# Kernel optimization log

Measured on AMD Instinct MI355X. Metric: run time of the kernel, lower is better.

The kernel has to match this reference:

```python
import math
import jax
import jax.numpy as jnp
from jax import lax

D_MODEL = 1024
BATCH = 16
SEQ = 2048
DEPTH = 4

GRID_W = 64
CTX_LEN = 256
N_MIXERS = 4
N_A = (DEPTH + 3) // N_MIXERS
N_B = (DEPTH + 2) // N_MIXERS
N_C = (DEPTH + 1) // N_MIXERS
N_D = DEPTH // N_MIXERS
EPS = 1e-6
ROPE_THETA = 10000.0
Q_BLOCK = 128

D_RNN = 1280
RG_BLOCKS = 8
RG_BW = D_RNN // RG_BLOCKS
RG_CONV = 4
RG_CONV_LEFT = 2
RG_C = 8.0

NA_HEADS = 16
NA_DH = D_MODEL // NA_HEADS
NA_KR = 8
NA_KC = 16

GQA_HEADS = 16
GQA_KV = 4
GQA_GROUP = GQA_HEADS // GQA_KV
GQA_DH = D_MODEL // GQA_HEADS

DIFF_HEADS = 8
DIFF_DH = D_MODEL // (2 * DIFF_HEADS)

D_FF = 2816
FFN_CONV = 3


def rmsnorm(x, g):
    xf = x.astype(jnp.float32)
    y = xf * lax.rsqrt(jnp.mean(xf * xf, axis=-1, keepdims=True) + EPS)
    return (y * g).astype(x.dtype)


def modulate(z, shift, scale):
    return z * (1.0 + scale) + shift


def dwconv(x, w, b, left):
    K, L = w.shape[0], x.shape[1]
    xp = jnp.pad(x, ((0, 0), (left, K - 1 - left), (0, 0)))
    y = b + w[0] * xp[:, 0:L]
    for k in range(1, K):
        y = y + w[k] * xp[:, k:k + L]
    return y


def axial_rope(L, dh):
    t = jnp.arange(L)
    row = (t // GRID_W).astype(jnp.float32)
    col = (t % GRID_W).astype(jnp.float32)
    n = dh // 4
    inv = ROPE_THETA ** (-jnp.arange(n, dtype=jnp.float32) / n)
    ang = jnp.concatenate([row[:, None] * inv, col[:, None] * inv], axis=-1)
    return jnp.cos(ang), jnp.sin(ang)


def apply_rope(x, cos, sin):
    x1, x2 = jnp.split(x, 2, axis=-1)
    return jnp.concatenate([x1 * cos - x2 * sin, x1 * sin + x2 * cos], axis=-1).astype(x.dtype)


def softmax_attend(q, k, v, scale):
    s = jnp.einsum('bkgqd,bksd->bkgqs', q, k).astype(jnp.float32) * scale
    p = jax.nn.softmax(s, axis=-1).astype(v.dtype)
    return jnp.einsum('bkgqs,bksd->bkgqd', p, v)


def over_query_blocks(fn, q, q_axis, out_axis):
    L = q.shape[q_axis]
    nb = L // Q_BLOCK
    qb = q.reshape(q.shape[:q_axis] + (nb, Q_BLOCK) + q.shape[q_axis + 1:])
    o = lax.map(fn, jnp.moveaxis(qb, q_axis, 0))
    o = jnp.moveaxis(o, 0, out_axis)
    return o.reshape(o.shape[:out_axis] + (L,) + o.shape[out_axis + 2:])


def block_diag_linear(x, w, b):
    xb = x.reshape(x.shape[:-1] + (RG_BLOCKS, RG_BW))
    return jnp.einsum('blnj,njk->blnk', xb, w).reshape(x.shape) + b


def rglru_coeffs(xr, wa, ba, wx, bx, lam):
    xf = xr.astype(jnp.float32)
    r = jax.nn.sigmoid(block_diag_linear(xf, wa, ba))
    i = jax.nn.sigmoid(block_diag_linear(xf, wx, bx))
    log_a = -RG_C * r * jax.nn.softplus(-lam.astype(jnp.float32))
    return jnp.exp(log_a), jnp.sqrt(-jnp.expm1(2.0 * log_a)) * (i * xf)


def linear_scan(a, b, h0, reverse):
    def combine(e1, e2):
        a1, b1 = e1
        a2, b2 = e2
        return a1 * a2, a2 * b1 + b2
    a_cum, h = lax.associative_scan(combine, (a, b), reverse=reverse, axis=1)
    return h if h0 is None else h + a_cum * h0[:, None]


def rglru_mixer(zl, zc, w_in, conv_w, conv_b, wa, ba, wx, bx, lam, w_out, need_ctx):
    def branches(z):
        g, xr = jnp.split(z @ w_in, 2, axis=-1)
        return jax.nn.gelu(g), dwconv(xr, conv_w, conv_b, RG_CONV_LEFT)
    gl, xl = branches(zl)
    gc, xc = branches(zc)
    lat_states, ctx_states = [], []
    for d in range(2):
        rev = d == 1
        a_c, b_c = rglru_coeffs(xc, wa[d], ba[d], wx[d], bx[d], lam[d])
        s_c = linear_scan(a_c, b_c, None, rev)
        h0 = s_c[:, 0] if rev else s_c[:, -1]
        a_l, b_l = rglru_coeffs(xl, wa[d], ba[d], wx[d], bx[d], lam[d])
        lat_states.append(linear_scan(a_l, b_l, h0, rev))
        ctx_states.append(s_c)
    y_lat = (gl * (lat_states[0] + lat_states[1])) @ w_out
    y_ctx = (gc * (ctx_states[0] + ctx_states[1])) @ w_out if need_ctx else None
    return y_lat, y_ctx


def na_mixer(zl, zc, w_in, rpb, w_out, need_ctx):
    B, S, _ = zl.shape
    rows = S // GRID_W
    kr = min(NA_KR, rows)
    scale = NA_DH ** -0.5

    def heads(z):
        q, k, v = jnp.split(z @ w_in, 3, axis=-1)
        sh = lambda t: t.reshape(z.shape[0], z.shape[1], NA_HEADS, NA_DH).transpose(0, 2, 1, 3)
        return sh(q), sh(k), sh(v)

    ql, kl, vl = heads(zl)
    qc, kc, vc = heads(zc)
    grid = lambda t: t.reshape(B, NA_HEADS, rows, GRID_W, NA_DH)
    qg, kg, vg = grid(ql), grid(kl), grid(vl)

    cols = jnp.arange(GRID_W)
    col_start = jnp.clip(cols - NA_KC // 2, 0, GRID_W - NA_KC)
    col_in = (cols[None, :] >= col_start[:, None]) & (cols[None, :] < col_start[:, None] + NA_KC)
    col_idx = jnp.clip(cols[None, :] - cols[:, None] + NA_KC - 1, 0, 2 * NA_KC - 2)
    row_start = jnp.clip(jnp.arange(rows) - kr // 2, 0, rows - kr)

    def row_block(r):
        rs = row_start[r]
        qb = lax.dynamic_index_in_dim(qg, r, axis=2, keepdims=False)
        kb = lax.dynamic_slice_in_dim(kg, rs, kr, axis=2)
        vb = lax.dynamic_slice_in_dim(vg, rs, kr, axis=2)
        dr = rs + jnp.arange(kr) - r + NA_KR - 1
        bias = rpb[:, dr][:, :, col_idx].transpose(0, 2, 1, 3)
        s = jnp.einsum('bhqd,bhrkd->bhqrk', qb, kb).astype(jnp.float32) * scale + bias
        s = jnp.where(col_in[:, None, :], s, -jnp.inf)
        s_ctx = jnp.einsum('bhqd,bhcd->bhqc', qb, kc).astype(jnp.float32) * scale
        p = jax.nn.softmax(jnp.concatenate([s.reshape(B, NA_HEADS, GRID_W, kr * GRID_W), s_ctx], axis=-1), axis=-1).astype(vb.dtype)
        p_lat = p[..., :kr * GRID_W].reshape(B, NA_HEADS, GRID_W, kr, GRID_W)
        return jnp.einsum('bhqrk,bhrkd->bhqd', p_lat, vb) + jnp.einsum('bhqc,bhcd->bhqd', p[..., kr * GRID_W:], vc)

    o = lax.map(row_block, jnp.arange(rows))
    y_lat = o.transpose(1, 0, 3, 2, 4).reshape(B, S, D_MODEL) @ w_out
    y_ctx = None
    if need_ctx:
        oc = softmax_attend(qc[:, :, None], kc, vc, scale)[:, :, 0]
        y_ctx = oc.transpose(0, 2, 1, 3).reshape(B, zc.shape[1], D_MODEL) @ w_out
    return y_lat, y_ctx


def gqa_mixer(zl, zc, w_in, q_norm, k_norm, w_out, need_ctx):
    scale = GQA_DH ** -0.5
    cos, sin = axial_rope(zl.shape[1], GQA_DH)

    def heads(z):
        B, L, _ = z.shape
        q, k, v = jnp.split(z @ w_in, [GQA_HEADS * GQA_DH, (GQA_HEADS + GQA_KV) * GQA_DH], axis=-1)
        q = rmsnorm(q.reshape(B, L, GQA_KV, GQA_GROUP, GQA_DH), q_norm).transpose(0, 2, 3, 1, 4)
        k = rmsnorm(k.reshape(B, L, GQA_KV, GQA_DH), k_norm).transpose(0, 2, 1, 3)
        v = v.reshape(B, L, GQA_KV, GQA_DH).transpose(0, 2, 1, 3)
        return q, k, v

    def merge(o):
        return o.transpose(0, 3, 1, 2, 4).reshape(o.shape[0], o.shape[3], D_MODEL) @ w_out

    ql, kl, vl = heads(zl)
    qc, kc, vc = heads(zc)
    ql, kl = apply_rope(ql, cos, sin), apply_rope(kl, cos, sin)
    k_all = jnp.concatenate([kl, kc], axis=2)
    v_all = jnp.concatenate([vl, vc], axis=2)
    ol = over_query_blocks(lambda qb: softmax_attend(qb, k_all, v_all, scale), ql, 3, 3)
    y_ctx = merge(softmax_attend(qc, kc, vc, scale)) if need_ctx else None
    return merge(ol), y_ctx


def diff_mixer(zl, zc, w_in, lq1, lk1, lq2, lk2, subln_g, w_out, lambda_init, need_ctx):
    scale = DIFF_DH ** -0.5
    cos, sin = axial_rope(zl.shape[1], DIFF_DH)
    f32 = jnp.float32
    lam = (jnp.exp(jnp.sum(lq1.astype(f32) * lk1.astype(f32)))
           - jnp.exp(jnp.sum(lq2.astype(f32) * lk2.astype(f32))) + lambda_init)

    def heads(z):
        B, L, _ = z.shape
        q, k, v = jnp.split(z @ w_in, 3, axis=-1)
        q = q.reshape(B, L, DIFF_HEADS, 2, DIFF_DH).transpose(0, 2, 3, 1, 4)
        k = k.reshape(B, L, DIFF_HEADS, 2, DIFF_DH).transpose(0, 2, 3, 1, 4)
        v = v.reshape(B, L, DIFF_HEADS, 2 * DIFF_DH).transpose(0, 2, 1, 3)
        return q, k, v

    def attend(q, k, v):
        s = jnp.einsum('bhiqd,bhikd->bhiqk', q, k).astype(f32) * scale
        p = jax.nn.softmax(s, axis=-1)
        a = (p[:, :, 0] - lam * p[:, :, 1]).astype(v.dtype)
        return jnp.einsum('bhqk,bhkd->bhqd', a, v)

    def merge(o):
        o = rmsnorm(o, subln_g) * (1.0 - lambda_init)
        return o.transpose(0, 2, 1, 3).reshape(o.shape[0], o.shape[2], D_MODEL) @ w_out

    ql, kl, vl = heads(zl)
    qc, kc, vc = heads(zc)
    ql, kl = apply_rope(ql, cos, sin), apply_rope(kl, cos, sin)
    k_all = jnp.concatenate([kl, kc], axis=3)
    v_all = jnp.concatenate([vl, vc], axis=2)
    ol = over_query_blocks(lambda qb: attend(qb, k_all, v_all), ql, 3, 2)
    y_ctx = merge(attend(qc, kc, vc)) if need_ctx else None
    return merge(ol), y_ctx


def conv_ffn(z, w_up, conv_w, conv_b, w_down):
    u = dwconv(z @ w_up, conv_w, conv_b, FFN_CONV // 2)
    g, v = jnp.split(u, 2, axis=-1)
    return (jax.nn.silu(g) * v) @ w_down


def setup_inputs(seed: int = 0) -> dict:
    key = jax.random.key(seed)
    ks = iter(jax.random.split(key, 40))
    f32 = jnp.float32
    D = D_MODEL

    def nrm(shape, scale):
        return jax.random.normal(next(ks), shape, f32) * scale

    def gain(shape):
        return 1.0 + nrm(shape, 0.05)

    u = jax.random.uniform(next(ks), (N_A, 2, D_RNN), f32, 0.9, 0.999)
    return {
        'x': nrm((BATCH, SEQ, D), 1.0),
        'c': nrm((BATCH, D), 1.0),
        'ctx': nrm((BATCH, CTX_LEN, D), 1.0),
        'c_ctx': nrm((D,), 1.0),
        'mod_w': nrm((DEPTH, D, 6 * D), 0.5 * D ** -0.5),
        'mod_b': nrm((DEPTH, 6 * D), 0.02),
        'norm1_g': gain((DEPTH, D)),
        'norm2_g': gain((DEPTH, D)),
        'rg_w_in': nrm((N_A, D, 2 * D_RNN), D ** -0.5),
        'rg_conv_w': nrm((N_A, RG_CONV, D_RNN), RG_CONV ** -0.5),
        'rg_conv_b': nrm((N_A, D_RNN), 0.02),
        'rg_wa': nrm((N_A, 2, RG_BLOCKS, RG_BW, RG_BW), RG_BW ** -0.5),
        'rg_ba': nrm((N_A, 2, D_RNN), 0.02),
        'rg_wx': nrm((N_A, 2, RG_BLOCKS, RG_BW, RG_BW), RG_BW ** -0.5),
        'rg_bx': nrm((N_A, 2, D_RNN), 0.02),
# ... rest of the reference not shown
```

## Files before the change

### kernel.hip

```cpp
#include <hip/hip_runtime.h>
#include <hip/hip_cooperative_groups.h>
#include <hip/hip_bf16.h>
#include <cmath>
#include <cstdio>
#include <cstdint>
namespace cg = cooperative_groups;
namespace pg8 {
#define PG8_LAS __attribute__((address_space(3)))
typedef unsigned short bf16_t;
typedef short bf16x8 __attribute__((ext_vector_type(8)));
typedef float f32x4 __attribute__((ext_vector_type(4)));
typedef unsigned u32x4 __attribute__((ext_vector_type(4)));
constexpr int BM = 256, BK = 64, HALF = 128, HTB = HALF * BK * 2  , STAGE_BYTES = 8 * HTB, NXCD = 8, WGM = 8;

__host__ __device__ __forceinline__ int lds_byte(int r, int c) { const int st = (r >> 4) * 2 + (c >> 5), rr = r & 15, cc = c & 31, ob = rr * 64 + cc * 2; return st * 1024 + (ob ^ (((ob >> 9) & 1) << 5)); }
__host__ __device__ __forceinline__ void stage_rc(int b, int& R, int& C) { const int st = b / 1024, sb = b % 1024, swz = sb ^ (((sb >> 9) & 1) << 5); R = (st >> 1) * 16 + swz / 64; C = (st & 1) * 32 + (swz % 64) / 2; }
__host__ __device__ __forceinline__ int perm32(int rho) { const int n = rho >> 4, i = rho & 15; return 8 * (i >> 2) + 4 * n + (i & 3); }

struct Unit { int pm, pn; };
struct Gemm { const bf16_t* A; const bf16_t* Bt; int M, N, K, lda, ldb, kdiv, kmul; };

struct StaticOrder {
    int nM, nN, nwg, G, c;
    __host__ __device__ void init(int M, int N, int G_, int c_) { nM = M / BM; nN = N / BM; nwg = nM * nN; G = G_; c = c_; }
// ... 305 lines not shown
namespace attn_body {
using bf16=__hip_bfloat16;
using bf16x8=__attribute__((ext_vector_type(8)))short;
using s16x4=__attribute__((ext_vector_type(4)))short;
using f32x16=__attribute__((ext_vector_type(16)))float;
using u32x4=__attribute__((ext_vector_type(4)))unsigned;
constexpr int D=64;
constexpr int NW=8,QBLK=32,QB=QBLK*NW,KVBLK=64;
__device__ __forceinline__ int crow(int r,int hi){return (r&3)+8*(r>>2)+4*hi;}
#define SBAR() __builtin_amdgcn_sched_barrier(0)
__device__ __forceinline__ void cmask(f32x16&p0,f32x16&p1,int jb,int qrel,int hi){
  const float NEG=-INFINITY; int kb=64*jb+4*hi;
  #pragma unroll
  for(int r=0;r<16;++r){int kv=kb+(r&3)+8*(r>>2); if(kv>qrel)p0[r]=NEG; if(kv+32>qrel)p1[r]=NEG;}
}


typedef __attribute__((address_space(3))) const char* lds_cptr0;
constexpr int NA_TAB=86016;
__device__ __forceinline__ void na_mask(f32x16&p0,f32x16&p1,int t,int qrow,int qcol,int hi,int ws0,lds_cptr0 tabp,float mhat){
  if(t<4){
    #pragma unroll
    for(int r=0;r<16;++r){p0[r]-=mhat;p1[r]-=mhat;}
    return; }
  const float NEG=-INFINITY; const int kr=ws0+(t-4);
  int rs=qrow-4; rs=rs<0?0:(rs>24?24:rs);
  if(kr<rs||kr>=rs+8){
    #pragma unroll
    for(int r=0;r<16;++r){p0[r]=NEG;p1[r]=NEG;}
    return; }
  int cs=qcol-8; cs=cs<0?0:(cs>48?48:cs);
  const unsigned tbase=(unsigned)(unsigned long)tabp+4u*(unsigned)((kr-qrow+7)*32+(15-qcol));
  #pragma unroll
  for(int g=0;g<4;++g){ float bv[4];
    #pragma unroll
    for(int k=0;k<4;++k){ const int r=4*g+k; const int kc=4*hi+(r&3)+8*(r>>2);
      const bool ok0=(unsigned)(kc-cs)<16u, ok1=(unsigned)(kc+32-cs)<16u;
      const unsigned ad=tbase+4u*(unsigned)(ok0?kc:(ok1?kc+32:cs));
      asm volatile("ds_read_b32 %0, %1":"=v"(bv[k]):"v"(ad):"memory"); }
    asm volatile("s_waitcnt lgkmcnt(0)":"+v"(bv[0]),"+v"(bv[1]),"+v"(bv[2]),"+v"(bv[3])::"memory");
    #pragma unroll
    for(int k=0;k<4;++k){ const int r=4*g+k; const int kc=4*hi+(r&3)+8*(r>>2);
      const bool ok0=(unsigned)(kc-cs)<16u, ok1=(unsigned)(kc+32-cs)<16u; const float b=bv[k]-mhat;
      p0[r]=ok0?p0[r]+b:NEG; p1[r]=ok1?p1[r]+b:NEG; } }
}
constexpr int NSLOT=3, SLOTB=8192;
constexpr int LDS_K=0, LDS_V=NSLOT*SLOTB, LDS_WS=2*NSLOT*SLOTB, LDS_OST=LDS_WS+NW*64*4, LDS_BYTES=LDS_OST+NW*4096;
constexpr float C2=0.125f*1.4426950408889634f;
__device__ __forceinline__ void glds16(const void*gsrc,unsigned lds_dst){unsigned keep;
  asm volatile("s_mov_b32 %0, m0\n\ts_mov_b32 m0, %2\n\ts_nop 0\n\tglobal_load_lds_dwordx4 %1, off\n\ts_mov_b32 m0, %0":"=&s"(keep):"v"(gsrc),"s"(lds_dst):"memory");}
__device__ __forceinline__ float max3f(float a,float b,float c){float r;asm("v_max3_f32 %0, %1, %2, %3":"=v"(r):"v"(a),"v"(b),"v"(c));return r;}
__device__ __forceinline__ float max2f(float a,float b){float r;asm("v_max_f32_e32 %0, %1, %2":"=v"(r):"v"(a),"v"(b));return r;}
__device__ __forceinline__ float fadd_s(float a,float b){float r;asm("v_add_f32_e32 %0, %1, %2":"=v"(r):"v"(a),"v"(b));return r;}
__device__ __forceinline__ float fsub_s(float a,float b){float r;asm("v_sub_f32_e32 %0, %1, %2":"=v"(r):"v"(a),"v"(b));return r;}
typedef float f32x2_t __attribute__((ext_vector_type(2))); typedef __bf16 bf16x2_t __attribute__((ext_vector_type(2)));
__device__ __forceinline__ unsigned cvtpk_s(float lo,float hi){f32x2_t v={lo,hi};bf16x2_t b=__builtin_convertvector(v,bf16x2_t);return __builtin_bit_cast(unsigned,b);}
#define WAIT_BAR(N) asm volatile("s_waitcnt vmcnt(" #N ") lgkmcnt(0)\n\ts_barrier":::"memory")

__device__ __forceinline__ void qkt(f32x16&p0,f32x16&p1,const char*Kslot,const bf16x8*qr,const f32x16&negm,int r32,int hi){
  const char*kb=Kslot+hi*1024+r32*16;
  #pragma unroll
  for(int d0=0;d0<4;++d0){
    const bf16x8 b0=*reinterpret_cast<const bf16x8*>(kb+d0*2048);
    const bf16x8 b1=*reinterpret_cast<const bf16x8*>(kb+d0*2048+512);
    if(d0==0){p0=__builtin_amdgcn_mfma_f32_32x32x16_bf16(b0,qr[0],negm,0,0,0);p1=__builtin_amdgcn_mfma_f32_32x32x16_bf16(b1,qr[0],negm,0,0,0);}
    else{p0=__builtin_amdgcn_mfma_f32_32x32x16_bf16(b0,qr[d0],p0,0,0,0);p1=__builtin_amdgcn_mfma_f32_32x32x16_bf16(b1,qr[d0],p1,0,0,0);}}
}
typedef __attribute__((address_space(3))) const char* lds_cptr;
typedef short v4i16_t __attribute__((ext_vector_type(4)));
__device__ __forceinline__ void kload8(bf16x8*kf,lds_cptr kp){
  kf[0]=*(const __attribute__((address_space(3))) bf16x8*)(kp);      kf[1]=*(const __attribute__((address_space(3))) bf16x8*)(kp+512);
  kf[2]=*(const __attribute__((address_space(3))) bf16x8*)(kp+2048); kf[3]=*(const __attribute__((address_space(3))) bf16x8*)(kp+2560);
  kf[4]=*(const __attribute__((address_space(3))) bf16x8*)(kp+4096); kf[5]=*(const __attribute__((address_space(3))) bf16x8*)(kp+4608);
  kf[6]=*(const __attribute__((address_space(3))) bf16x8*)(kp+6144); kf[7]=*(const __attribute__((address_space(3))) bf16x8*)(kp+6656);
}
// ... 156 lines not shown
  #undef DMA_K
  #undef TOFF
  #undef DMA_V
  #undef CMASK
  #undef START
  #undef RESC
  #undef ROT
}
constexpr int ATTN_LDS_BYTES=LDS_BYTES;
#undef SBAR
#undef WAIT_BAR
}
#define LAS __attribute__((address_space(3)))
typedef unsigned short bf16_t;
typedef float f32x4 __attribute__((ext_vector_type(4)));
typedef unsigned u32x4 __attribute__((ext_vector_type(4)));
typedef unsigned u32x2 __attribute__((ext_vector_type(2)));
using pg8::f2bf; using pg8::pk2; using pg8::bf2f; using pg8::bflo; using pg8::bfhi; using pg8::sigmoidf_;

constexpr int NWAVES = 8, NTHREADS = 512;
constexpr int D = 1024, NB = 16, SEQ = 2048, CTX = 256, ML = NB * SEQ, MC = NB * CTX, MT = ML + MC, DFF = 2816, DRNN = 1280, KVR = SEQ + CTX;
constexpr int NTL = ML / 256, NTT = MT / 256;
constexpr size_t MiB = 1u << 20;
constexpr size_t WS_ROPE = 512 * 1024;
constexpr size_t WS_MODS = 1 * MiB;
constexpr size_t WS_XC = 3 * MiB;
constexpr size_t WS_WIN = 19 * MiB, WS_WOUT = 25 * MiB, WS_WUP = 28 * MiB, WS_WDN = 39 * MiB, WS_WGT = 45 * MiB;
constexpr size_t WS_DYN = 48 * MiB;
constexpr size_t WS_G = WS_DYN, WS_ZRG = WS_DYN + 90 * MiB, WS_XCONV = WS_ZRG, WS_LA0 = WS_DYN + 180 * MiB, WS_B0 = WS_DYN + 270 * MiB, WS_LA1 = WS_DYN + 360 * MiB;
constexpr size_t OUT_CAR = 90 * MiB;
constexpr size_t WS_Z = WS_DYN, WS_Q = WS_DYN + 72 * MiB, WS_K = WS_DYN + 144 * MiB, WS_V = WS_DYN + 225 * MiB, WS_O = WS_DYN + 306 * MiB, WS_O1 = WS_DYN;
constexpr size_t WS_H = WS_DYN + 72 * MiB, WS_EDGE = WS_DYN + 270 * MiB;
constexpr size_t WS_NEED = 498 * MiB;
constexpr int LDS_XCH = 131072, LDS_BYTES = 147456;

struct Args { const float* in[36]; float* out; unsigned char* ws; int ph_lo, ph_hi; };
typedef const __attribute__((address_space(4))) Args KArgs;
enum { I_X = 0, I_C, I_CTX, I_CCTX, I_MODW, I_MODB, I_N1G, I_N2G, I_RGWIN, I_RGCW, I_RGCB, I_RGWA, I_RGBA, I_RGWX, I_RGBX, I_RGLAM, I_RGWOUT, I_NAWIN, I_NARPB, I_NAWOUT,
       I_GQWIN, I_GQQN, I_GQKN, I_GQWOUT, I_DFWIN, I_DFLQ1, I_DFLK1, I_DFLQ2, I_DFLK2, I_DFSUB, I_DFWOUT, I_FFUP, I_FFCW, I_FFCB, I_FFDN, I_FING };

__device__ __forceinline__ float wave_sum(float v) {
#pragma unroll
    for (int o = 1; o < 64; o <<= 1) v += __shfl_xor(v, o);
    return v;
}

struct RowId   { __device__ __forceinline__ int operator()(int n) const { return n; } };
struct RowHead { __device__ __forceinline__ int operator()(int n) const { const int r = n & 255; return (n & ~255) + 128 * ((r >> 5) & 1) + 32 * (r >> 6) + (r & 31); } };
struct RowUp   { __device__ __forceinline__ int operator()(int n) const { const int bj = n >= DFF ? 1 : 0, ch = n - bj * DFF; return 256 * (ch >> 7) + 128 * bj + (ch & 127); } };
template <class RM> __device__ __forceinline__ void transpose_weight(const float* W, int K, int N, bf16_t* WT, RM rm, LAS float* scr, int gw, int ngw, int lane) {
    const int nblk = N / 32, items = (K / 64) * nblk;
    for (int it = gw; it < items; it += ngw) {
        const int kb = it / nblk, nb = it % nblk, k0 = 64 * kb, n0 = 32 * nb;
#pragma unroll 8
        for (int i = 0; i < 32; ++i) { const int kk = 2 * i + (lane >> 5); scr[kk * 33 + (lane & 31)] = W[(size_t)(k0 + kk) * N + n0 + (lane & 31)]; }
        asm volatile("s_waitcnt lgkmcnt(0)" ::: "memory");
        const int c = lane & 7;
#pragma unroll
        for (int j = 0; j < 4; ++j) { const int n = (lane >> 3) + 8 * j; const LAS float* s = scr + (8 * c) * 33 + n;
            u32x4 o; o.x = pk2(s[0 * 33], s[1 * 33]); o.y = pk2(s[2 * 33], s[3 * 33]); o.z = pk2(s[4 * 33], s[5 * 33]); o.w = pk2(s[6 * 33], s[7 * 33]);
            *(u32x4*)(WT + (size_t)rm(n0 + n) * K + k0 + 8 * c) = o; }
        asm volatile("s_waitcnt lgkmcnt(0)" ::: "memory");
    }
}
__device__ __forceinline__ void build_gate_weights(const float* wa, const float* wx, bf16_t* WT, int gtid, int ngt) {
    for (int it = gtid; it < 6144 * 32; it += ngt) {
        const int row = it >> 5, k0 = (it & 31) * 8; const int pn = row >> 8, s = row & 255, d = s >> 7, wc = (s >> 5) & 3, fq = (s >> 3) & 3, g = (s >> 2) & 1, e = s & 3;
// ... 155 lines not shown
        for (int e = 0; e < 16; ++e) ss += v[e] * v[e];
        ss += __shfl_xor(ss, 1); ss += __shfl_xor(ss, 2); ss += __shfl_xor(ss, 4);
        const float ri = rsqrtf(ss * (1.0f / 128.0f) + 1e-6f) * post; const float* gp = sg + 16 * (lane & 7);
#pragma unroll
        for (int h = 0; h < 2; ++h) { u32x4 o; o.x = pk2(v[8 * h + 0] * ri * gp[8 * h + 0], v[8 * h + 1] * ri * gp[8 * h + 1]); o.y = pk2(v[8 * h + 2] * ri * gp[8 * h + 2], v[8 * h + 3] * ri * gp[8 * h + 3]);
            o.z = pk2(v[8 * h + 4] * ri * gp[8 * h + 4], v[8 * h + 5] * ri * gp[8 * h + 5]); o.w = pk2(v[8 * h + 6] * ri * gp[8 * h + 6], v[8 * h + 7] * ri * gp[8 * h + 7]); *(u32x4*)(O0 + off + 8 * h) = o; } }
}

__device__ __forceinline__ void ffn_edge_phase(const float* EDGE, bf16_t* H, const float* cw, const float* cb, int gtid, int ngt) {
    for (int it = gtid; it < NB * 7 * 22 * 128; it += ngt) { const int s = it & 127, pn = (it >> 7) % 22, bd = (it >> 7) / 22, b = bd / 7, j = bd % 7; const int pa = 8 * b + j, pb = pa + 1;
        float cvA[2], cvB[2];
#pragma unroll
        for (int bj = 0; bj < 2; ++bj) { const int sc = 128 * bj + s, wcol = bj * DFF + 128 * pn + s;
            const float a254 = EDGE[((size_t)(pa * 4 + 2) * 22 + pn) * 256 + sc], a255 = EDGE[((size_t)(pa * 4 + 3) * 22 + pn) * 256 + sc], b0 = EDGE[((size_t)(pb * 4 + 0) * 22 + pn) * 256 + sc], b1 = EDGE[((size_t)(pb * 4 + 1) * 22 + pn) * 256 + sc];
            const float w0 = cw[wcol], w1 = cw[5632 + wcol], w2 = cw[2 * 5632 + wcol], bv = cb[wcol];
            cvA[bj] = bv + w0 * a254 + w1 * a255 + w2 * b0; cvB[bj] = bv + w0 * a255 + w1 * b0 + w2 * b1; }
        H[(size_t)(pa * 256 + 255) * DFF + 128 * pn + s] = (bf16_t)f2bf(cvA[0] * sigmoidf_(cvA[0]) * cvA[1]);
        H[(size_t)(pb * 256) * DFF + 128 * pn + s] = (bf16_t)f2bf(cvB[0] * sigmoidf_(cvB[0]) * cvB[1]); }
}

typedef attn_body::bf16 abf;
template <int MODE> __device__ __forceinline__ void attention_phase(KArgs& a, char* lds, int vcu, int tid) {
    unsigned char* ws = a.ws;
    const abf* Q = (const abf*)(ws + WS_Q); const abf* K = (const abf*)(ws + WS_K); const abf* V = (const abf*)(ws + WS_V); abf* O = (abf*)(ws + WS_O); abf* O1 = (abf*)(ws + WS_O1);
    constexpr int NLU = MODE == 2 ? 256 : 128, NCU = MODE == 2 ? 0 : 16, NPB = NLU + NCU;
    const int xcd = vcu >> 5, j = vcu & 31;
    for (int k = j; k < 2 * NPB; k += 32) {
        const int b = 2 * xcd + k / NPB, rem = k % NPB;
        if (rem < NLU) {
            const int hp = rem >> 3, qb = rem & 7; const size_t qrow = (size_t)b * SEQ + qb * 256, kv0 = (size_t)b * KVR;
            if constexpr (MODE == 0) {
                const int r0 = 4 * qb; int rs = r0 - 4; rs = rs < 0 ? 0 : rs; const int ws0 = rs > 20 ? 20 : rs;
                { LAS float* tab = (LAS float*)((LAS char*)lds + attn_body::NA_TAB); const float* rp = a.in[I_NARPB] + hp * 15 * 31;
                  if (tid < 480) { const int dr = tid >> 5, dc = tid & 31; tab[tid] = dc < 31 ? rp[dr * 31 + dc] * 1.4426950408889634f : 0.f; } }
                attn_body::attn_unit<1024, 1024, 1024, true, 8>(Q + qrow * D + hp * 64, K + (kv0 + SEQ) * 1024 + hp * 64, V + (kv0 + SEQ) * 1024 + hp * 64, O + qrow * D + hp * 64, 16, 4, (long)(ws0 - 4) * 64 - SEQ, lds, r0, ws0);
            } else if constexpr (MODE == 1) {
                attn_body::attn_unit<1024, 256, 1024, false, 8>(Q + qrow * D + hp * 64, K + kv0 * 256 + (hp >> 2) * 64, V + kv0 * 256 + (hp >> 2) * 64, O + qrow * D + hp * 64, 36, 36, 0L, lds, 0, 0);
            } else {
                const int h = hp >> 2, i = (hp >> 1) & 1, vh = hp & 1;
                attn_body::attn_unit<1024, 1024, 1024, false, 8>(Q + qrow * D + h * 128 + i * 64, K + kv0 * 1024 + h * 128 + i * 64, V + kv0 * 1024 + h * 128 + vh * 64, (i ? O1 : O) + qrow * D + h * 128 + vh * 64, 36, 36, 0L, lds, 0, 0);
            }
        } else {
            const int hp = rem - NLU; const size_t qrow = (size_t)ML + (size_t)b * CTX, kv0 = (size_t)b * KVR + SEQ;
            if constexpr (MODE == 0) attn_body::attn_unit<1024, 1024, 1024, false, 8>(Q + qrow * D + hp * 64, K + kv0 * 1024 + hp * 64, V + kv0 * 1024 + hp * 64, O + qrow * D + hp * 64, 4, 4, 0L, lds, 0, 0);
            else if constexpr (MODE == 1) attn_body::attn_unit<1024, 256, 1024, false, 8>(Q + qrow * D + hp * 64, K + kv0 * 256 + (hp >> 2) * 64, V + kv0 * 256 + (hp >> 2) * 64, O + qrow * D + hp * 64, 4, 4, 0L, lds, 0, 0);
        }
    }
}

#ifndef MK_MULTI
#define MK_MULTI 0
#endif
#define P_MODS ((float*)(ws + WS_MODS))
#define P_ML (P_MODS + (size_t)l * 17 * 6144)
#define P_XC ((float*)(ws + WS_XC))
#define P_ROPE ((const float*)(ws + WS_ROPE))
#define P_WIN ((bf16_t*)(ws + WS_WIN))
#define P_WOUT ((bf16_t*)(ws + WS_WOUT))
#define P_WUP ((bf16_t*)(ws + WS_WUP))
#define P_WDN ((bf16_t*)(ws + WS_WDN))
#define P_WGT ((bf16_t*)(ws + WS_WGT))
#define P_XLIN (l == 0 ? AP->in[I_X] : (const float*)out)
#define P_XCIN (l == 0 ? AP->in[I_CTX] : (const float*)P_XC)
#define P_Z1 ((bf16_t*)(ws + (l == 0 ? WS_ZRG : WS_Z)))
#define P_G ((bf16_t*)(ws + WS_G))
#define P_XR ((bf16_t*)out)
#define P_XCV ((bf16_t*)(ws + WS_XCONV))
#define P_LA0 ((bf16_t*)(ws + WS_LA0))
#define P_B0 ((bf16_t*)(ws + WS_B0))
#define P_LA1 ((bf16_t*)(ws + WS_LA1))
#define P_B1 ((bf16_t*)out)
#define P_CAR ((float*)((unsigned char*)out + OUT_CAR))
#define P_Q ((bf16_t*)(ws + WS_Q))
#define P_K ((bf16_t*)(ws + WS_K))
#define P_V ((bf16_t*)(ws + WS_V))
#define P_O ((bf16_t*)(ws + WS_O))
#define P_O1 ((bf16_t*)(ws + WS_O1))
#define P_Z2 ((bf16_t*)(ws + WS_Z))
#define P_H ((bf16_t*)(ws + WS_H))
#define P_EDGE ((float*)(ws + WS_EDGE))
#define P_FCW (AP->in[I_FFCW] + (size_t)l * 3 * 5632)
#define P_FCB (AP->in[I_FFCB] + (size_t)l * 5632)
template <int KIND> __global__ void __launch_bounds__(NTHREADS, 2) trunk_fwd(Args args) {
    extern __shared__ __attribute__((aligned(16))) unsigned char lds_raw[];
    LAS unsigned char* lds = (LAS unsigned char*)lds_raw;
    const int G = gridDim.x, ngw = G * NWAVES, ngt = G * NTHREADS;
#define FRESH() int tid = threadIdx.x, bx = blockIdx.x; asm volatile("" : "+v"(tid), "+s"(bx)); const int lane = tid & 63, wave = __builtin_amdgcn_readfirstlane(tid >> 6); \
    const int vcu = (G % 8 == 0) ? (bx % 8) * (G / 8) + bx / 8 : bx, gw = bx * NWAVES + wave, gtid = bx * NTHREADS + tid; (void)lane; (void)vcu; (void)gw; (void)gtid; \
    KArgs* AP = (KArgs*)__builtin_amdgcn_kernarg_segment_ptr(); asm volatile("" : "+s"(AP)); unsigned char* ws = AP->ws; float* out = AP->out; (void)ws; (void)out
    const int lo = args.ph_lo, hi = args.ph_hi;
    int ph = 0;
#if MK_MULTI
#define SEAM() do { ++ph; } while (0)
#else
    cg::grid_group grid = cg::this_grid();
#define SEAM() do { ++ph; __syncthreads(); grid.sync(); } while (0)
#endif
#define RUNK(k) ((KIND < 0 || KIND == (k)) && lo <= ph && ph < hi)
    const int BIG = 1 << 30;

    if (RUNK(0)) { FRESH(); mods_phase(*AP, lds, tid, wave, lane); __syncthreads(); convert_layer_weights(*AP, 0, lds, gw, ngw, wave, lane, gtid, ngt); }
    SEAM();

    for (int l = 0; l < 4; ++l) {
        const bool ctx_out = l < 3;
        if (RUNK(0)) { FRESH(); if (l > 0) convert_layer_weights(*AP, l, lds, gw, ngw, wave, lane, gtid, ngt);
            norm_phase(P_XLIN, P_XCIN, AP->in[I_N1G] + l * D, P_ML, P_ML + 1024, P_Z1, MT, gw, ngw, lane); }
        SEAM();
        if (l == 0) {
            if (RUNK(1)) { FRESH(); pg8::Gemm g{P_Z1, P_WIN, MT, 2 * DRNN, D, D, D, BIG, 0}; pg8::StaticOrder S; S.init(MT, 2 * DRNN, G, bx); pg8::EpiRG E{P_G, P_XR};
                pg8::gemm_phase<pg8::EpiRG, pg8::StaticOrder, true, true>(lds, g, S, E); }
            SEAM();
            if (RUNK(0)) { FRESH(); rg_conv_phase(P_XR, P_XCV, AP->in[I_RGCW], AP->in[I_RGCB], gtid, ngt); }
            SEAM();
            if (RUNK(2)) { FRESH(); pg8::Gemm g{P_XCV, P_WGT, MT, 6144, 256, DRNN, 256, 3, 160}; pg8::StaticOrder S; S.init(MT, 6144, G, bx);
                pg8::EpiGates E{P_LA0, P_B0, P_LA1, P_B1};
                pg8::gemm_phase<pg8::EpiGates, pg8::StaticOrder, true, true>(lds, g, S, E); }
            SEAM();
            if (RUNK(0)) { FRESH(); rg_scan1_phase(P_LA0, P_B0, P_LA1, P_B1, P_XCV, AP->in[I_RGBA], AP->in[I_RGBX], AP->in[I_RGLAM], P_CAR, gtid, ngt); }
            SEAM();
            if (RUNK(0)) { FRESH(); rg_scan2_phase(P_LA0, P_B0, P_LA1, P_B1, P_XCV, AP->in[I_RGBA], AP->in[I_RGBX], AP->in[I_RGLAM], P_CAR, P_G, gtid, ngt); }
            SEAM();
        } else {
            if (RUNK(3)) { FRESH();
                const int N = l == 2 ? 1536 : 3 * D;
                pg8::Gemm g{P_Z1, P_WIN, MT, N, D, D, D, BIG, 0}; pg8::StaticOrder S; S.init(MT, N, G, bx);
                pg8::EpiQKV E{P_Q, P_K, P_V, 4, l == 2 ? 1 : 4, l == 2 ? 256 : 1024, l == 2 ? 1 : 0, l >= 2 ? 1 : 0, AP->in[I_GQQN], AP->in[I_GQKN], P_ROPE};
                pg8::gemm_phase<pg8::EpiQKV, pg8::StaticOrder, true, true>(lds, g, S, E); }
            SEAM();
            if (l == 1) { if (RUNK(4)) { FRESH(); attention_phase<0>(*AP, (char*)lds_raw, vcu, tid); } }
            else if (l == 2) { if (RUNK(5)) { FRESH(); attention_phase<1>(*AP, (char*)lds_raw, vcu, tid); } }
            else { if (RUNK(6)) { FRESH(); attention_phase<2>(*AP, (char*)lds_raw, vcu, tid); } }
            SEAM();
            if (l == 3) {
                if (RUNK(0)) { FRESH(); float s1 = 0.f, s2 = 0.f;
                    for (int i = 0; i < 64; ++i) { s1 += AP->in[I_DFLQ1][i] * AP->in[I_DFLK1][i]; s2 += AP->in[I_DFLQ2][i] * AP->in[I_DFLK2][i]; }
                    const float linit = 0.8f - 0.6f * expf(-0.3f * 3.0f); const float lamv = expf(s1) - expf(s2) + linit;
                    diff_combine_phase(P_O, P_O1, AP->in[I_DFSUB], lamv, 1.0f - linit, gw, ngw, lane); }
                SEAM();
            }
        }
        const int Mres = ctx_out ? MT : ML;
        if (RUNK(7)) { FRESH(); const int Kmix = l == 0 ? DRNN : D; pg8::Gemm g{l == 0 ? P_G : P_O, P_WOUT, Mres, D, Kmix, Kmix, Kmix, BIG, 0}; pg8::StaticOrder S; S.init(Mres, D, G, bx);
            pg8::EpiResid E{P_XLIN, P_XCIN, out, P_XC, P_ML + 2 * 1024};
            pg8::gemm_phase<pg8::EpiResid, pg8::StaticOrder, true, true>(lds, g, S, E); }
        SEAM();
        if (RUNK(0)) { FRESH(); norm_phase(out, P_XC, AP->in[I_N2G] + l * D, P_ML + 3 * 1024, P_ML + 4 * 1024, P_Z2, Mres, gw, ngw, lane); }
        SEAM();
        if (RUNK(8)) { FRESH(); pg8::Gemm g{P_Z2, P_WUP, Mres, 2 * DFF, D, D, D, BIG, 0}; pg8::StaticOrder S; S.init(Mres, 2 * DFF, G, bx);
            pg8::EpiFFNUp E{P_H, P_EDGE, P_FCW, P_FCB, (LAS float*)(lds + LDS_XCH)};
            pg8::gemm_phase<pg8::EpiFFNUp, pg8::StaticOrder, true, true>(lds, g, S, E); }
        SEAM();
        if (RUNK(0)) { FRESH(); ffn_edge_phase(P_EDGE, P_H, P_FCW, P_FCB, gtid, ngt); }
        SEAM();
        if (RUNK(7)) { FRESH(); pg8::Gemm g{P_H, P_WDN, Mres, D, DFF, DFF, DFF, BIG, 0}; pg8::StaticOrder S; S.init(Mres, D, G, bx);
            pg8::EpiResid E{out, P_XC, out, P_XC, P_ML + 5 * 1024};
            pg8::gemm_phase<pg8::EpiResid, pg8::StaticOrder, true, true>(lds, g, S, E); }
        SEAM();
    }
    if (RUNK(0)) { FRESH(); final_norm_phase(out, AP->in[I_FING], gw, ngw, lane); }
#undef SEAM
#undef RUNK
#undef FRESH
}
constexpr int N_PHASES = 1 + (1 + 5 + 4 + 1) + 2 * (1 + 2 + 5) + (1 + 3 + 5) + 1;
typedef void (*kern_t)(Args);
static void build_kind_table(int* kinds) {
    int n = 0; kinds[n++] = 0;
    for (int l = 0; l < 4; ++l) { kinds[n++] = 0;
        if (l == 0) { kinds[n++] = 1; kinds[n++] = 0; kinds[n++] = 2; kinds[n++] = 0; kinds[n++] = 0; }
        else { kinds[n++] = 3; kinds[n++] = 3 + l; if (l == 3) kinds[n++] = 0; }
        kinds[n++] = 7; kinds[n++] = 0; kinds[n++] = 8; kinds[n++] = 0; kinds[n++] = 7; }
    kinds[n++] = 0;
    if (n != N_PHASES) fprintf(stderr, "kernel_launch: phase table has %d entries, expected %d\n", n, N_PHASES);
}

extern "C" void kernel_launch(void* const* d_in, const int* in_sizes, int n_in, void* d_out, int out_size, void* d_ws, size_t ws_size, hipStream_t stream) {
    static int grid = 0;
#if MK_MULTI
    static const kern_t kerns[9] = {trunk_fwd<0>, trunk_fwd<1>, trunk_fwd<2>, trunk_fwd<3>, trunk_fwd<4>, trunk_fwd<5>, trunk_fwd<6>, trunk_fwd<7>, trunk_fwd<8>};
    constexpr int NK = 9;
#else
    static const kern_t kerns[1] = {trunk_fwd<-1>};
    constexpr int NK = 1;
#endif
    if (grid == 0) {
        if (n_in != 36 || out_size != ML * D || ws_size < WS_NEED) { fprintf(stderr, "kernel_launch: unexpected problem (n_in %d, out %d, ws %zu); nothing launched\n", n_in, out_size, ws_size); grid = -1; return; }
        int dev = 0, cus = 0, per_cu = 0;
        if (hipGetDevice(&dev) != hipSuccess || hipDeviceGetAttribute(&cus, hipDeviceAttributeMultiprocessorCount, dev) != hipSuccess) { grid = -1; return; }
        for (int k = 0; k < NK; ++k)
            if (hipFuncSetAttribute((const void*)kerns[k], hipFuncAttributeMaxDynamicSharedMemorySize, LDS_BYTES) != hipSuccess) { fprintf(stderr, "kernel_launch: hipFuncSetAttribute failed\n"); grid = -1; return; }
        if (hipOccupancyMaxActiveBlocksPerMultiprocessor(&per_cu, (const void*)kerns[0], NTHREADS, LDS_BYTES) != hipSuccess || per_cu < 1) { fprintf(stderr, "kernel_launch: occupancy query says %d\n", per_cu); per_cu = 1; }
        (void)hipGetLastError();
        grid = cus * per_cu;
        if (grid > 256) grid = 256;
// ... 17 lines not shown
```

Measured before the change: 7.767 ms.

## Replace cooperative grid sync with hierarchical per-XCD atomic barrier

Swaps the cooperative-groups grid.sync at each phase seam for a custom two-level barrier. Workgroups first arrive on a per-XCD counter, then the last arriver on each XCD joins a top-level counter, using relaxed atomics plus agent-scope fences and a spin timeout; the first seam still uses grid.sync to register participants. It also splits the neighbourhood-attention bias-table LDS reads into smaller batched inline-asm groups, and adds a compile-time PROBE_DUP macro that can repeat phases for timing. The risks are correctness if the atomics or fences are subtly wrong, reuse of the first workspace words as barrier state, and a timeout path that could let a barrier pass early.

```diff
diff --git a/kernel.hip b/kernel.hip
--- a/kernel.hip
+++ b/kernel.hip
@@ -361,15 +361,14 @@
   int cs=qcol-8; cs=cs<0?0:(cs>48?48:cs);
   const unsigned tbase=(unsigned)(unsigned long)tabp+4u*(unsigned)((kr-qrow+7)*32+(15-qcol));
   #pragma unroll
-  for(int g=0;g<4;++g){ float bv[4];
+  for(int g=0;g<8;++g){ float bv[2]; unsigned ad[2];
     #pragma unroll
-    for(int k=0;k<4;++k){ const int r=4*g+k; const int kc=4*hi+(r&3)+8*(r>>2);
+    for(int k=0;k<2;++k){ const int r=2*g+k; const int kc=4*hi+(r&3)+8*(r>>2);
       const bool ok0=(unsigned)(kc-cs)<16u, ok1=(unsigned)(kc+32-cs)<16u;
-      const unsigned ad=tbase+4u*(unsigned)(ok0?kc:(ok1?kc+32:cs));
-      asm volatile("ds_read_b32 %0, %1":"=v"(bv[k]):"v"(ad):"memory"); }
-    asm volatile("s_waitcnt lgkmcnt(0)":"+v"(bv[0]),"+v"(bv[1]),"+v"(bv[2]),"+v"(bv[3])::"memory");
+      ad[k]=tbase+4u*(unsigned)(ok0?kc:(ok1?kc+32:cs)); }
+    asm volatile("ds_read_b32 %0, %2\n\tds_read_b32 %1, %3\n\ts_waitcnt lgkmcnt(0)":"=&v"(bv[0]),"=&v"(bv[1]):"v"(ad[0]),"v"(ad[1]):"memory");
     #pragma unroll
-    for(int k=0;k<4;++k){ const int r=4*g+k; const int kc=4*hi+(r&3)+8*(r>>2);
+    for(int k=0;k<2;++k){ const int r=2*g+k; const int kc=4*hi+(r&3)+8*(r>>2);
       const bool ok0=(unsigned)(kc-cs)<16u, ok1=(unsigned)(kc+32-cs)<16u; const float b=bv[k]-mhat;
       p0[r]=ok0?p0[r]+b:NEG; p1[r]=ok1?p1[r]+b:NEG; } }
 }
@@ -592,7 +591,7 @@
 constexpr size_t WS_Z = WS_DYN, WS_Q = WS_DYN + 72 * MiB, WS_K = WS_DYN + 144 * MiB, WS_V = WS_DYN + 225 * MiB, WS_O = WS_DYN + 306 * MiB, WS_O1 = WS_DYN;
 constexpr size_t WS_H = WS_DYN + 72 * MiB, WS_EDGE = WS_DYN + 270 * MiB;
 constexpr size_t WS_NEED = 498 * MiB;
-constexpr int LDS_XCH = 131072, LDS_BYTES = 147456;
+constexpr int LDS_XCH = 131072, LDS_BARST = 139264 + 64, LDS_BYTES = 147456;
 
 struct Args { const float* in[36]; float* out; unsigned char* ws; int ph_lo, ph_hi; };
 typedef const __attribute__((address_space(4))) Args KArgs;
@@ -814,7 +813,8 @@
             if constexpr (MODE == 0) {
                 const int r0 = 4 * qb; int rs = r0 - 4; rs = rs < 0 ? 0 : rs; const int ws0 = rs > 20 ? 20 : rs;
                 { LAS float* tab = (LAS float*)((LAS char*)lds + attn_body::NA_TAB); const float* rp = a.in[I_NARPB] + hp * 15 * 31;
-                  if (tid < 480) { const int dr = tid >> 5, dc = tid & 31; tab[tid] = dc < 31 ? rp[dr * 31 + dc] * 1.4426950408889634f : 0.f; } }
+                  int t2 = threadIdx.x; asm volatile("" : "+v"(t2));
+                  if (t2 < 480) { const int dr = t2 >> 5, dc = t2 & 31; tab[t2] = dc < 31 ? rp[dr * 31 + dc] * 1.4426950408889634f : 0.f; } }
                 attn_body::attn_unit<1024, 1024, 1024, true, 8>(Q + qrow * D + hp * 64, K + (kv0 + SEQ) * 1024 + hp * 64, V + (kv0 + SEQ) * 1024 + hp * 64, O + qrow * D + hp * 64, 16, 4, (long)(ws0 - 4) * 64 - SEQ, lds, r0, ws0);
             } else if constexpr (MODE == 1) {
                 attn_body::attn_unit<1024, 256, 1024, false, 8>(Q + qrow * D + hp * 64, K + kv0 * 256 + (hp >> 2) * 64, V + kv0 * 256 + (hp >> 2) * 64, O + qrow * D + hp * 64, 36, 36, 0L, lds, 0, 0);
@@ -828,6 +828,75 @@
             else if constexpr (MODE == 1) attn_body::attn_unit<1024, 256, 1024, false, 8>(Q + qrow * D + hp * 64, K + kv0 * 256 + (hp >> 2) * 64, V + kv0 * 256 + (hp >> 2) * 64, O + qrow * D + hp * 64, 4, 4, 0L, lds, 0, 0);
         }
     }
+}
+
+typedef unsigned gu32;
+#define XB_TMO      128
+#define XB_XCNT(j)  (256  + 64 * (j))
+#define XB_XSUB(j)  (1280 + 64 * (j))
+#define XB_XGEN(j)  (2304 + 64 * (j))
+#define XB_TOP      3328
+#define XB_TOPGEN   3392
+#define XCD_BAR_WORDS 3456
+#define XB_SPIN_CAP (1u << 18)
+
+__device__ __forceinline__ unsigned xb_ld(unsigned* p)              { return __hip_atomic_load(p, __ATOMIC_RELAXED, __HIP_MEMORY_SCOPE_AGENT); }
+__device__ __forceinline__ unsigned xb_add(unsigned* p, unsigned v) { return __hip_atomic_fetch_add(p, v, __ATOMIC_RELAXED, __HIP_MEMORY_SCOPE_AGENT); }
+__device__ __forceinline__ unsigned xb_xcc_id() { return (unsigned)__builtin_amdgcn_s_getreg((3 << 11) | 20) & 0xFu; }
+#define XB_SPIN(cond, bar) do { unsigned _sp = 0; while (cond) { __builtin_amdgcn_s_sleep(1); \
+    if ((++_sp & 255u) == 0u) { if (xb_ld(&(bar)[XB_TMO])) break; if (_sp > XB_SPIN_CAP) { atomicAdd(&(bar)[XB_TMO], 1u); break; } } } } while (0)
+
+struct XcdBarrier {
+    unsigned* bar; unsigned x;
+    volatile LAS unsigned* st;
+};
+
+__device__ __forceinline__ XcdBarrier xcd_barrier_post(unsigned* bar, volatile LAS unsigned* st) {
+    XcdBarrier b; b.bar = bar; b.x = xb_xcc_id(); b.st = st;
+    if (threadIdx.x == 0) (void)xb_add(&bar[XB_XCNT(b.x)], 1u);
+    return b;
+}
+__device__ __forceinline__ void xcd_barrier_complete(unsigned* bar, unsigned x, unsigned& nloc, unsigned& nx) {
+    const unsigned G = gridDim.x * gridDim.y * gridDim.z;
+    unsigned sum, cnt, mine, sp = 0u;
+    for (;;) {
+        sum = 0u; cnt = 0u; mine = 0u;
+#pragma unroll
+        for (unsigned j = 0; j < 16; ++j) { const unsigned c = xb_ld(&bar[XB_XCNT(j)]); sum += c; cnt += (c > 0u) ? 1u : 0u; mine = (j == x) ? c : mine; }
+        if (sum == G) break;
+        __builtin_amdgcn_s_sleep(1);
+        if ((++sp & 255u) == 0u) { if (xb_ld(&bar[XB_TMO])) break; if (sp > XB_SPIN_CAP) { atomicAdd(&bar[XB_TMO], 1u); break; } }
+    }
+    nloc = mine > 0u ? mine : 1u; nx = cnt > 0u ? cnt : 1u;
+}
+
+__device__ __forceinline__ void xcd_barrier(const XcdBarrier& b) {
+    asm volatile("s_waitcnt vmcnt(0)" ::: "memory");
+    __syncthreads();
+    if (threadIdx.x == 0) {
+        unsigned* bar = b.bar;
+        __builtin_amdgcn_s_waitcnt(0);
+        unsigned nloc = b.st[0], nx = b.st[1];
+        if (nloc == 0u) { xcd_barrier_complete(bar, b.x, nloc, nx); b.st[0] = nloc; b.st[1] = nx; }
+        const unsigned old = xb_add(&bar[XB_XSUB(b.x)], 1u);
+        const unsigned gen = old / nloc;
+        if (old + 1u == (gen + 1u) * nloc) {
+            __builtin_amdgcn_fence(__ATOMIC_RELEASE, "agent");
+            asm volatile("s_waitcnt vmcnt(0)" ::: "memory");
+            const unsigned og = xb_add(&bar[XB_TOP], 1u);
+            const unsigned tg = og / nx;
+            if (og + 1u == (tg + 1u) * nx) xb_add(&bar[XB_TOPGEN], 1u);
+            else XB_SPIN(xb_ld(&bar[XB_TOPGEN]) == tg, bar);
+            __builtin_amdgcn_fence(__ATOMIC_ACQUIRE, "agent");
+            xb_add(&bar[XB_XGEN(b.x)], 1u);
+            asm volatile("s_waitcnt vmcnt(0)" ::: "memory");
+        } else {
+            XB_SPIN(xb_ld(&bar[XB_XGEN(b.x)]) == gen, bar);
+            __builtin_amdgcn_fence(__ATOMIC_ACQUIRE, "agent");
+            asm volatile("s_waitcnt vmcnt(0)" ::: "memory");
+        }
+    }
+    __syncthreads();
 }
 
 #ifndef MK_MULTI
@@ -872,47 +941,58 @@
     KArgs* AP = (KArgs*)__builtin_amdgcn_kernarg_segment_ptr(); asm volatile("" : "+s"(AP)); unsigned char* ws = AP->ws; float* out = AP->out; (void)ws; (void)out
     const int lo = args.ph_lo, hi = args.ph_hi;
     int ph = 0;
+#if !MK_MULTI
+    volatile LAS unsigned* bst = (volatile LAS unsigned*)(lds + LDS_BARST);
+    if (threadIdx.x < 2) bst[threadIdx.x] = 0u;
+    __syncthreads();
+    if (blockIdx.x == 0) for (int i = threadIdx.x; i < 4096; i += NTHREADS) __hip_atomic_store((unsigned*)args.ws + i, 0u, __ATOMIC_RELAXED, __HIP_MEMORY_SCOPE_AGENT);
+    XcdBarrier xbar; xbar.bar = (unsigned*)args.ws; xbar.x = 0; xbar.st = bst;
+#endif
 #if MK_MULTI
 #define SEAM() do { ++ph; } while (0)
 #else
     cg::grid_group grid = cg::this_grid();
-#define SEAM() do { ++ph; __syncthreads(); grid.sync(); } while (0)
+#define SEAM() do { if (ph == 0) { __syncthreads(); grid.sync(); xbar = xcd_barrier_post((unsigned*)args.ws, bst); } else { xcd_barrier(xbar); } ++ph; } while (0)
 #endif
 #define RUNK(k) ((KIND < 0 || KIND == (k)) && lo <= ph && ph < hi)
+#ifndef PROBE_DUP
+#define PROBE_DUP 0
+#endif
+#define DUP(c) for (int dup_ = 0; dup_ < (((PROBE_DUP >> (c)) & 1) + 1); ++dup_)
     const int BIG = 1 << 30;
 
-    if (RUNK(0)) { FRESH(); mods_phase(*AP, lds, tid, wave, lane); __syncthreads(); convert_layer_weights(*AP, 0, lds, gw, ngw, wave, lane, gtid, ngt); }
+    DUP(0) if (RUNK(0)) { FRESH(); mods_phase(*AP, lds, tid, wave, lane); __syncthreads(); convert_layer_weights(*AP, 0, lds, gw, ngw, wave, lane, gtid, ngt); }
     SEAM();
 
     for (int l = 0; l < 4; ++l) {
         const bool ctx_out = l < 3;
-        if (RUNK(0)) { FRESH(); if (l > 0) convert_layer_weights(*AP, l, lds, gw, ngw, wave, lane, gtid, ngt);
+        DUP(1) if (RUNK(0)) { FRESH(); if (l > 0) convert_layer_weights(*AP, l, lds, gw, ngw, wave, lane, gtid, ngt);
             norm_phase(P_XLIN, P_XCIN, AP->in[I_N1G] + l * D, P_ML, P_ML + 1024, P_Z1, MT, gw, ngw, lane); }
         SEAM();
         if (l == 0) {
-            if (RUNK(1)) { FRESH(); pg8::Gemm g{P_Z1, P_WIN, MT, 2 * DRNN, D, D, D, BIG, 0}; pg8::StaticOrder S; S.init(MT, 2 * DRNN, G, bx); pg8::EpiRG E{P_G, P_XR};
+            DUP(2) if (RUNK(1)) { FRESH(); pg8::Gemm g{P_Z1, P_WIN, MT, 2 * DRNN, D, D, D, BIG, 0}; pg8::StaticOrder S; S.init(MT, 2 * DRNN, G, bx); pg8::EpiRG E{P_G, P_XR};
                 pg8::gemm_phase<pg8::EpiRG, pg8::StaticOrder, true, true>(lds, g, S, E); }
             SEAM();
-            if (RUNK(0)) { FRESH(); rg_conv_phase(P_XR, P_XCV, AP->in[I_RGCW], AP->in[I_RGCB], gtid, ngt); }
+            DUP(5) if (RUNK(0)) { FRESH(); rg_conv_phase(P_XR, P_XCV, AP->in[I_RGCW], AP->in[I_RGCB], gtid, ngt); }
             SEAM();
-            if (RUNK(2)) { FRESH(); pg8::Gemm g{P_XCV, P_WGT, MT, 6144, 256, DRNN, 256, 3, 160}; pg8::StaticOrder S; S.init(MT, 6144, G, bx);
+            DUP(5) if (RUNK(2)) { FRESH(); pg8::Gemm g{P_XCV, P_WGT, MT, 6144, 256, DRNN, 256, 3, 160}; pg8::StaticOrder S; S.init(MT, 6144, G, bx);
                 pg8::EpiGates E{P_LA0, P_B0, P_LA1, P_B1};
                 pg8::gemm_phase<pg8::EpiGates, pg8::StaticOrder, true, true>(lds, g, S, E); }
             SEAM();
-            if (RUNK(0)) { FRESH(); rg_scan1_phase(P_LA0, P_B0, P_LA1, P_B1, P_XCV, AP->in[I_RGBA], AP->in[I_RGBX], AP->in[I_RGLAM], P_CAR, gtid, ngt); }
+            DUP(5) if (RUNK(0)) { FRESH(); rg_scan1_phase(P_LA0, P_B0, P_LA1, P_B1, P_XCV, AP->in[I_RGBA], AP->in[I_RGBX], AP->in[I_RGLAM], P_CAR, gtid, ngt); }
             SEAM();
             if (RUNK(0)) { FRESH(); rg_scan2_phase(P_LA0, P_B0, P_LA1, P_B1, P_XCV, AP->in[I_RGBA], AP->in[I_RGBX], AP->in[I_RGLAM], P_CAR, P_G, gtid, ngt); }
             SEAM();
         } else {
-            if (RUNK(3)) { FRESH();
+            DUP(2) if (RUNK(3)) { FRESH();
                 const int N = l == 2 ? 1536 : 3 * D;
                 pg8::Gemm g{P_Z1, P_WIN, MT, N, D, D, D, BIG, 0}; pg8::StaticOrder S; S.init(MT, N, G, bx);
                 pg8::EpiQKV E{P_Q, P_K, P_V, 4, l == 2 ? 1 : 4, l == 2 ? 256 : 1024, l == 2 ? 1 : 0, l >= 2 ? 1 : 0, AP->in[I_GQQN], AP->in[I_GQKN], P_ROPE};
                 pg8::gemm_phase<pg8::EpiQKV, pg8::StaticOrder, true, true>(lds, g, S, E); }
             SEAM();
-            if (l == 1) { if (RUNK(4)) { FRESH(); attention_phase<0>(*AP, (char*)lds_raw, vcu, tid); } }
-            else if (l == 2) { if (RUNK(5)) { FRESH(); attention_phase<1>(*AP, (char*)lds_raw, vcu, tid); } }
-            else { if (RUNK(6)) { FRESH(); attention_phase<2>(*AP, (char*)lds_raw, vcu, tid); } }
+            if (l == 1) { DUP(3) if (RUNK(4)) { FRESH(); attention_phase<0>(*AP, (char*)lds_raw, vcu, tid); } }
+            else if (l == 2) { DUP(3) if (RUNK(5)) { FRESH(); attention_phase<1>(*AP, (char*)lds_raw, vcu, tid); } }
+            else { DUP(3) if (RUNK(6)) { FRESH(); attention_phase<2>(*AP, (char*)lds_raw, vcu, tid); } }
             SEAM();
             if (l == 3) {
                 if (RUNK(0)) { FRESH(); float s1 = 0.f, s2 = 0.f;
@@ -927,9 +1007,9 @@
             pg8::EpiResid E{P_XLIN, P_XCIN, out, P_XC, P_ML + 2 * 1024};
             pg8::gemm_phase<pg8::EpiResid, pg8::StaticOrder, true, true>(lds, g, S, E); }
         SEAM();
-        if (RUNK(0)) { FRESH(); norm_phase(out, P_XC, AP->in[I_N2G] + l * D, P_ML + 3 * 1024, P_ML + 4 * 1024, P_Z2, Mres, gw, ngw, lane); }
+        DUP(1) if (RUNK(0)) { FRESH(); norm_phase(out, P_XC, AP->in[I_N2G] + l * D, P_ML + 3 * 1024, P_ML + 4 * 1024, P_Z2, Mres, gw, ngw, lane); }
         SEAM();
-        if (RUNK(8)) { FRESH(); pg8::Gemm g{P_Z2, P_WUP, Mres, 2 * DFF, D, D, D, BIG, 0}; pg8::StaticOrder S; S.init(Mres, 2 * DFF, G, bx);
+        DUP(4) if (RUNK(8)) { FRESH(); pg8::Gemm g{P_Z2, P_WUP, Mres, 2 * DFF, D, D, D, BIG, 0}; pg8::StaticOrder S; S.init(Mres, 2 * DFF, G, bx);
             pg8::EpiFFNUp E{P_H, P_EDGE, P_FCW, P_FCB, (LAS float*)(lds + LDS_XCH)};
             pg8::gemm_phase<pg8::EpiFFNUp, pg8::StaticOrder, true, true>(lds, g, S, E); }
         SEAM();
@@ -943,6 +1023,7 @@
     if (RUNK(0)) { FRESH(); final_norm_phase(out, AP->in[I_FING], gw, ngw, lane); }
 #undef SEAM
 #undef RUNK
+#undef DUP
 #undef FRESH
 }
 constexpr int N_PHASES = 1 + (1 + 5 + 4 + 1) + 2 * (1 + 2 + 5) + (1 + 3 + 5) + 1;
```

Result: faster. 7.175 ms (-7.6%).
